# Kernel optimization log

Hardware: AMD Instinct MI355X
Metric: run time of the kernel (lower is better)

The kernel has to match this reference:

```python
import jax, jax.numpy as jnp
from jax import lax

D_MODEL = 2048
BATCH = 4
SEQ = 2048
DEPTH = 4
DEC_BATCH = 16
DEC_SEQ = 64
PAST_LEN = 4096


CONV_DIM = D_MODEL // 4
CONV_WIDTH = 31
POOL_DIM = D_MODEL // 4
POOL_WINDOWS = (2, 4, 8, 16)
POOL_GROUPS = len(POOL_WINDOWS)
POOL_GROUP_DIM = POOL_DIM // POOL_GROUPS
POOL_MAX = max(POOL_WINDOWS)
RWKV_DIM = D_MODEL // 2
HEAD_SIZE = 64
RWKV_HEADS = RWKV_DIM // HEAD_SIZE
DECAY_LORA = 64
AAA_LORA = 64
GATE_LORA = 64
RWKV_PROJ = 3 * RWKV_DIM + DECAY_LORA + AAA_LORA + GATE_LORA
MIX_DIM = CONV_DIM + POOL_DIM + RWKV_DIM
IN_PROJ = 2 * CONV_DIM + POOL_DIM + RWKV_PROJ
D_FF = -(-(8 * D_MODEL) // (3 * 256)) * 256

RMS_EPS = 1e-6
LN_EPS = 1e-5
GN_EPS = 64e-5


def rms_norm(x, g):
    xf = x.astype(jnp.float32)
    y = xf * lax.rsqrt(jnp.mean(xf * xf, axis=-1, keepdims=True) + RMS_EPS)
    return (y * g.astype(jnp.float32)).astype(x.dtype)


def conv_mixer(z, hist, conv_w, conv_b, ln_g, ln_b):
    val, gate = jnp.split(z, 2, axis=-1)
    u = val * jax.nn.sigmoid(gate)
    u_pad = jnp.concatenate([hist.astype(u.dtype), u], axis=1)
    h = lax.conv_general_dilated(u_pad, conv_w[:, None, :].astype(u.dtype), window_strides=(1,),
                                 padding='VALID', dimension_numbers=('NWC', 'WIO', 'NWC'),
                                 feature_group_count=CONV_DIM) + conv_b
    hf = h.astype(jnp.float32)
    mu = jnp.mean(hf, axis=-1, keepdims=True)
    var = jnp.mean(jnp.square(hf - mu), axis=-1, keepdims=True)
    hn = (hf - mu) * lax.rsqrt(var + LN_EPS) * ln_g.astype(jnp.float32) + ln_b.astype(jnp.float32)
    out = jax.nn.silu(hn).astype(z.dtype)
    return out, u_pad[:, -(CONV_WIDTH - 1):]


def pool_mixer(p, hist, start_pos, pool_w, pool_scale):
    B, L, _ = p.shape
    p_pad = jnp.concatenate([hist.astype(p.dtype), p], axis=1)
    pf = p_pad.astype(jnp.float32)
    csum = jnp.concatenate([jnp.zeros_like(pf[:, :1]), jnp.cumsum(pf, axis=1)], axis=1)
    end = csum[:, POOL_MAX:]
    pos = start_pos + jnp.arange(L)
    means = []
    for gi, w in enumerate(POOL_WINDOWS):
        sl = slice(gi * POOL_GROUP_DIM, (gi + 1) * POOL_GROUP_DIM)
        begin = csum[:, POOL_MAX - w:POOL_MAX - w + L, sl]
        cnt = jnp.minimum(w, pos + 1).astype(jnp.float32)[None, :, None]
        means.append((end[..., sl] - begin) / cnt)
    d = (jnp.concatenate(means, axis=-1) - pf[:, POOL_MAX - 1:]).astype(p.dtype)
    d = jnp.einsum('blgc,gcd->blgd', d.reshape(B, L, POOL_GROUPS, POOL_GROUP_DIM), pool_w)
    out = d.reshape(B, L, POOL_DIM) * pool_scale
    return out, p_pad[:, -(POOL_MAX - 1):]


def rwkv_mixer(q, shift_prev, wkv_state, mu, w0, w_up, a0, a_up, g_up, k_k, k_a, r_k, gn_g, gn_b):
    B, L, _ = q.shape
    H, N = RWKV_HEADS, HEAD_SIZE
    f32 = jnp.float32
    q_prev = jnp.concatenate([shift_prev.astype(q.dtype), q[:, :-1]], axis=1)
    qs = q + (q_prev - q) * mu
    c0 = 3 * RWKV_DIM
    r, k, v, w_lo, a_lo, g_lo = jnp.split(
        qs, [RWKV_DIM, 2 * RWKV_DIM, c0, c0 + DECAY_LORA, c0 + DECAY_LORA + AAA_LORA], axis=-1)
    w = -jax.nn.softplus(-(w0 + jnp.tanh(w_lo) @ w_up).astype(f32)) - 0.5
    decay = jnp.exp(-jnp.exp(w))
    a = jax.nn.sigmoid((a0 + a_lo @ a_up).astype(f32))
    g = jax.nn.sigmoid(g_lo) @ g_up
    hd = lambda t: t.astype(f32).reshape(B, L, H, N)
    r, k, v, decay, a = hd(r), hd(k), hd(v), hd(decay), hd(a)
    kk = k * k_k.astype(f32).reshape(H, N)
    kk = kk * lax.rsqrt(jnp.maximum(jnp.sum(kk * kk, axis=-1, keepdims=True), 1e-24))
    k = k * (1.0 + (a - 1.0) * k_a.astype(f32).reshape(H, N))

    def step(S, inp):
        r_t, w_t, k_t, v_t, kk_t, a_t = inp
        sa = jnp.einsum('bhij,bhj->bhi', S, -kk_t)
        S = (S * w_t[:, :, None, :] + sa[..., None] * (kk_t * a_t)[:, :, None, :]
             + v_t[..., None] * k_t[:, :, None, :])
        return S, jnp.einsum('bhij,bhj->bhi', S, r_t)

    xs = tuple(jnp.moveaxis(t, 1, 0) for t in (r, decay, k, v, kk, a))
    S_final, y = lax.scan(step, wkv_state.astype(f32), xs)
    y = jnp.moveaxis(y, 0, 1)
    ym = jnp.mean(y, axis=-1, keepdims=True)
    yv = jnp.mean(jnp.square(y - ym), axis=-1, keepdims=True)
    yn = (y - ym) * lax.rsqrt(yv + GN_EPS) * gn_g.astype(f32).reshape(H, N) + gn_b.astype(f32).reshape(H, N)
    bonus = jnp.sum(r * k * r_k.astype(f32), axis=-1, keepdims=True) * v
    out = (yn + bonus).reshape(B, L, RWKV_DIM).astype(q.dtype) * g
    return out, q[:, -1:], S_final


def trunk(x, cache_conv, cache_pool, state_shift, state_wkv, start_pos,
          norm_mix, w_in, conv_w, conv_b, conv_ln_g, conv_ln_b, pool_w, pool_scale,
          shift_mu, decay_w0, decay_up, iclr_a0, iclr_up, gate_up, k_k, k_a, r_k, gn_g, gn_b,
          w_out, norm_ffn, ffn_gate, ffn_up, ffn_down, norm_final):
    conv_list, pool_list, shift_list, wkv_list = [], [], [], []
    for l in range(DEPTH):
        h = rms_norm(x, norm_mix[l])
        z = h @ w_in[l]
        z_conv, z_pool, z_rwkv = jnp.split(z, [2 * CONV_DIM, 2 * CONV_DIM + POOL_DIM], axis=-1)
        o_conv, c_new = conv_mixer(z_conv, cache_conv[l], conv_w[l], conv_b[l], conv_ln_g[l], conv_ln_b[l])
        o_pool, p_new = pool_mixer(z_pool, cache_pool[l], start_pos, pool_w[l], pool_scale[l])
        o_rwkv, s_new, S_new = rwkv_mixer(z_rwkv, state_shift[l], state_wkv[l], shift_mu[l], decay_w0[l],
                                          decay_up[l], iclr_a0[l], iclr_up[l], gate_up[l], k_k[l], k_a[l],
                                          r_k[l], gn_g[l], gn_b[l])
        x = x + jnp.concatenate([o_conv, o_pool, o_rwkv], axis=-1) @ w_out[l]
        h = rms_norm(x, norm_ffn[l])
        x = x + (jax.nn.silu(h @ ffn_gate[l]) * (h @ ffn_up[l])) @ ffn_down[l]
        conv_list.append(c_new)
        pool_list.append(p_new)
        shift_list.append(s_new)
        wkv_list.append(S_new)
    y = rms_norm(x, norm_final)
    return (y, jnp.stack(conv_list), jnp.stack(pool_list), jnp.stack(shift_list), jnp.stack(wkv_list))


def setup_inputs(seed: int = 0) -> dict:
    key = jax.random.key(seed)
    ks = iter(jax.random.split(key, 40))
    nrm = lambda shape, s: jax.random.normal(next(ks), shape, jnp.float32) * s
    uni = lambda shape, lo, hi: jax.random.uniform(next(ks), shape, jnp.float32, lo, hi)
    H, N = RWKV_HEADS, HEAD_SIZE
    return {
        'x_prompt': nrm((BATCH, SEQ, D_MODEL), 1.0),
        'x_sample': nrm((DEC_BATCH, DEC_SEQ, D_MODEL), 1.0),
        'cache_conv': nrm((DEPTH, DEC_BATCH, CONV_WIDTH - 1, CONV_DIM), 0.5),
        'cache_pool': nrm((DEPTH, DEC_BATCH, POOL_MAX - 1, POOL_DIM), 1.0),
        'state_shift': nrm((DEPTH, DEC_BATCH, 1, RWKV_PROJ), 1.0),
        'state_wkv': nrm((DEPTH, DEC_BATCH, H, N, N), 0.5),
        'norm_mix': 1.0 + nrm((DEPTH, D_MODEL), 0.05),
        'w_in': nrm((DEPTH, D_MODEL, IN_PROJ), D_MODEL ** -0.5),
        'conv_w': nrm((DEPTH, CONV_WIDTH, CONV_DIM), CONV_WIDTH ** -0.5),
        'conv_b': nrm((DEPTH, CONV_DIM), 0.02),
        'conv_ln_g': 1.0 + nrm((DEPTH, CONV_DIM), 0.05),
        'conv_ln_b': nrm((DEPTH, CONV_DIM), 0.02),
        'pool_w': nrm((DEPTH, POOL_GROUPS, POOL_GROUP_DIM, POOL_GROUP_DIM), POOL_GROUP_DIM ** -0.5),
        'pool_scale': uni((DEPTH, POOL_DIM), 0.5, 1.5),
        'shift_mu': uni((DEPTH, RWKV_PROJ), 0.0, 1.0),
        'decay_w0': uni((DEPTH, RWKV_DIM), -5.0, 1.0),
        'decay_up': nrm((DEPTH, DECAY_LORA, RWKV_DIM), 0.1),
        'iclr_a0': nrm((DEPTH, RWKV_DIM), 0.1),
        'iclr_up': nrm((DEPTH, AAA_LORA, RWKV_DIM), AAA_LORA ** -0.5),
        'gate_up': nrm((DEPTH, GATE_LORA, RWKV_DIM), GATE_LORA ** -0.5),
        'k_k': 0.85 + nrm((DEPTH, RWKV_DIM), 0.05),
        'k_a': 1.0 + nrm((DEPTH, RWKV_DIM), 0.05),
        'r_k': nrm((DEPTH, H, N), 0.1),
        'gn_g': 1.0 + nrm((DEPTH, RWKV_DIM), 0.05),
        'gn_b': nrm((DEPTH, RWKV_DIM), 0.02),
        'w_out': nrm((DEPTH, MIX_DIM, D_MODEL), MIX_DIM ** -0.5),
        'norm_ffn': 1.0 + nrm((DEPTH, D_MODEL), 0.05),
        'ffn_gate': nrm((DEPTH, D_MODEL, D_FF), D_MODEL ** -0.5),
        'ffn_up': nrm((DEPTH, D_MODEL, D_FF), D_MODEL ** -0.5),
        'ffn_down': nrm((DEPTH, D_FF, D_MODEL), D_FF ** -0.5),
        'norm_final': 1.0 + nrm((D_MODEL,), 0.05),
    }


def reference(x_prompt, x_sample, cache_conv, cache_pool, state_shift, state_wkv,
              norm_mix, w_in, conv_w, conv_b, conv_ln_g, conv_ln_b, pool_w, pool_scale,
              shift_mu, decay_w0, decay_up, iclr_a0, iclr_up, gate_up, k_k, k_a, r_k, gn_g, gn_b,
              w_out, norm_ffn, ffn_gate, ffn_up, ffn_down, norm_final):
    weights = (norm_mix, w_in, conv_w, conv_b, conv_ln_g, conv_ln_b, pool_w, pool_scale,
               shift_mu, decay_w0, decay_up, iclr_a0, iclr_up, gate_up, k_k, k_a, r_k, gn_g, gn_b,
               w_out, norm_ffn, ffn_gate, ffn_up, ffn_down, norm_final)
    bp = x_prompt.shape[0]
    dt = x_prompt.dtype
    zc = jnp.zeros((DEPTH, bp, CONV_WIDTH - 1, CONV_DIM), dt)
    zp = jnp.zeros((DEPTH, bp, POOL_MAX - 1, POOL_DIM), dt)
    zs = jnp.zeros((DEPTH, bp, 1, RWKV_PROJ), dt)
    zw = jnp.zeros((DEPTH, bp, RWKV_HEADS, HEAD_SIZE, HEAD_SIZE), jnp.float32)
    y_prompt, p_conv, p_pool, p_shift, p_wkv = trunk(x_prompt, zc, zp, zs, zw, 0, *weights)
    y_sample, s_conv, s_pool, s_shift, s_wkv = trunk(x_sample, cache_conv, cache_pool, state_shift,
                                                     state_wkv, PAST_LEN, *weights)
    return (y_prompt, y_sample, p_conv, p_pool, p_shift, p_wkv, s_conv, s_pool, s_shift, s_wkv)
```

## Files before the change

### kernel.hip

```cpp
#include <hip/hip_runtime.h>
#include <hip/hip_cooperative_groups.h>
#include <cstdio>
#include <cstdint>
namespace cg = cooperative_groups;

namespace pg8 {
#define PG8_LAS __attribute__((address_space(3)))
typedef unsigned short bf16_t;
typedef short bf16x8 __attribute__((ext_vector_type(8)));
typedef float f32x4 __attribute__((ext_vector_type(4)));
typedef unsigned u32x4 __attribute__((ext_vector_type(4)));
constexpr int BM = 256, BK = 64, HALF = 128, HTB = HALF * BK * 2  , STAGE_BYTES = 8 * HTB, NXCD = 8, WGM = 8;

__host__ __device__ __forceinline__ int lds_byte(int r, int c) { const int st = (r >> 4) * 2 + (c >> 5), rr = r & 15, cc = c & 31, ob = rr * 64 + cc * 2; return st * 1024 + (ob ^ (((ob >> 9) & 1) << 5)); }
__host__ __device__ __forceinline__ void stage_rc(int b, int& R, int& C) { const int st = b / 1024, sb = b % 1024, swz = sb ^ (((sb >> 9) & 1) << 5); R = (st >> 1) * 16 + swz / 64; C = (st & 1) * 32 + (swz % 64) / 2; }
__host__ __device__ __forceinline__ int perm32(int rho) { const int n = rho >> 4, i = rho & 15; return 8 * (i >> 2) + 4 * n + (i & 3); }

struct Unit { int pm, pn, k0, nt, part; };
struct Gemm { const bf16_t* A; const bf16_t* Bt; int M, N, K; };

struct StaticOrder {
    int nM, nN, nwg, G, c, ntfull;
    __host__ __device__ void init(int M, int N, int K, int G_, int c_) { nM = M / BM; nN = N / BM; nwg = nM * nN; G = G_; c = c_; ntfull = K / BK; }
    __host__ __device__ __forceinline__ bool next(int i, Unit& u) const {
// ... 487 lines not shown
            else { const bf16* zr = Z + (size_t)(t0 + ii - 30) * NZ; pv[k] = bf2f(zr[c]); pg[k] = bf2f(zr[512 + c]); } }
#pragma unroll
        for (int k = 0; k < 31; ++k) { const int ii = hf * 31 + k;
            const float u = (ii < 30 && first) ? pv[k] : pv[k] * sigm(pg[k]);
            if (ii >= 32 && lastit) oc[(ii - 32) * 512 + c] = u;
#pragma unroll
            for (int oi = 0; oi < 32; ++oi) { const int j = ii - oi; if (j >= 0 && j <= 30) acc[oi] += w[j] * u; }
        }
    }
#pragma unroll
    for (int oi = 0; oi < 32; ++oi) lds[oi * 512 + c] = acc[oi];
    __syncthreads();
    const int wave = tid >> 6, lane = tid & 63;
    const f32x4 g0 = *(const f32x4*)(kp->in[10] + l * 512 + lane * 8), g1 = *(const f32x4*)(kp->in[10] + l * 512 + lane * 8 + 4);
    const f32x4 b0 = *(const f32x4*)(kp->in[11] + l * 512 + lane * 8), b1 = *(const f32x4*)(kp->in[11] + l * 512 + lane * 8 + 4);
#pragma unroll
    for (int q = 0; q < 4; ++q) {
        const int oi = wave * 4 + q;
        f32x4 a = *(const LAS f32x4*)(lds + oi * 512 + lane * 8), b = *(const LAS f32x4*)(lds + oi * 512 + lane * 8 + 4);
        const float mean = wave_sum((a.x + a.y) + (a.z + a.w) + (b.x + b.y) + (b.z + b.w)) * (1.0f / 512.0f);
        a = a - mean; b = b - mean;
        const float var = wave_sum((a.x * a.x + a.y * a.y) + (a.z * a.z + a.w * a.w) + (b.x * b.x + b.y * b.y) + (b.z * b.z + b.w * b.w)) * (1.0f / 512.0f);
        const float rstd = __builtin_amdgcn_rsqf(var + LN_EPS);
        a = a * rstd * g0 + b0; b = b * rstd * g1 + b1;
        float o[8] = {a.x, a.y, a.z, a.w, b.x, b.y, b.z, b.w};
#pragma unroll
        for (int k = 0; k < 8; ++k) o[k] = o[k] * sigm(o[k]);
        u32x4 wv; wv.x = pk2(o[0], o[1]); wv.y = pk2(o[2], o[3]); wv.z = pk2(o[4], o[5]); wv.w = pk2(o[6], o[7]);
        *(u32x4*)(MIX + (size_t)(t0 + oi) * D + lane * 8) = wv;
    }
    __syncthreads();
}
__device__ __forceinline__ void pool_item(KP kp, int l, int item, LAS unsigned char* ldsb, int tid_in) {
    const int tid = launder_v(tid_in);
    const bf16* Z = (const bf16*)(kp->ws + WS_Z); bf16* MIX = (bf16*)(kp->ws + WS_MIX);
    LAS float* pp = (LAS float*)ldsb;
    LAS bf16* db = (LAS bf16*)(ldsb + 47 * 512 * 4);
    const int t0 = item * 32;
    int s, tau0, Ls; bool prompt;
    if (t0 < TP) { s = t0 >> 11; tau0 = t0 & 2047; Ls = 2048; prompt = true; } else { s = (t0 - TP) >> 6; tau0 = (t0 - TP) & 63; Ls = 64; prompt = false; }
    const int c = tid;
    const bool first = (tau0 == 0), lastit = (tau0 + 32 == Ls);
    float* op = prompt ? kp->out + O_POOL_P + (size_t)((l * 4 + s) * 15) * 512 : kp->out + O_POOL_S + (size_t)((l * 16 + s) * 15) * 512;
    const float* cp = kp->in[3] + (size_t)((l * 16 + s) * 15) * 512;
    {
        float pvl[47];
#pragma unroll
        for (int ii = 0; ii < 47; ++ii) {
            if (ii < 15 && first) pvl[ii] = prompt ? 0.f : cp[ii * 512 + c];
            else pvl[ii] = bf2f(Z[(size_t)(t0 + ii - 15) * NZ + 1024 + c]);
        }
#pragma unroll
        for (int ii = 0; ii < 47; ++ii) {
            pp[ii * 512 + c] = pvl[ii];
            if (ii >= 32 && lastit) op[(ii - 32) * 512 + c] = pvl[ii];
        }
    }
    const int gi = c >> 7, w = 2 << gi;
    for (int oi = 0; oi < 32; ++oi) {
        float sum = 0.f;
        for (int k = 0; k < w; ++k) sum += pp[(oi + 15 - k) * 512 + c];
        const int cnt = prompt ? min(w, tau0 + oi + 1) : w;
        const float d = sum * __builtin_amdgcn_rcpf((float)cnt) - pp[(oi + 15) * 512 + c];
        db[oi * 520 + c] = (bf16)f2bf(d);
    }
    __syncthreads();
    const int lane = tid & 63, wave = tid >> 6, n16 = lane & 15, q = lane >> 4, g = wave >> 1, nh = wave & 1;
    const bf16* WT = (const bf16*)(kp->ws + WS_POOLW) + (size_t)g * 128 * 128;
    bfx8 Bf[4][4];
#pragma unroll
    for (int nt = 0; nt < 4; ++nt)
#pragma unroll
        for (int ks = 0; ks < 4; ++ks) Bf[nt][ks] = *(const bfx8*)(WT + (size_t)(nh * 64 + nt * 16 + n16) * 128 + ks * 32 + q * 8);
    float scale[4];
#pragma unroll
    for (int nt = 0; nt < 4; ++nt) scale[nt] = kp->in[13][l * 512 + g * 128 + nh * 64 + nt * 16 + n16];
#pragma unroll
    for (int mt = 0; mt < 2; ++mt) {
        bfx8 Af[4];
#pragma unroll
        for (int ks = 0; ks < 4; ++ks) Af[ks] = *(const LAS bfx8*)(db + (mt * 16 + n16) * 520 + g * 128 + ks * 32 + q * 8);
        f32x4 acc[4];
#pragma unroll
        for (int nt = 0; nt < 4; ++nt) { acc[nt] = (f32x4){0.f, 0.f, 0.f, 0.f};
#pragma unroll
            for (int ks = 0; ks < 4; ++ks) acc[nt] = __builtin_amdgcn_mfma_f32_16x16x32_bf16(Af[ks], Bf[nt][ks], acc[nt], 0, 0, 0); }
#pragma unroll
        for (int nt = 0; nt < 4; ++nt)
#pragma unroll
            for (int r = 0; r < 4; ++r) MIX[(size_t)(t0 + mt * 16 + 4 * q + r) * D + 512 + g * 128 + nh * 64 + nt * 16 + n16] = (bf16)f2bf(acc[nt][r] * scale[nt]);
    }
    __syncthreads();
}
__device__ __forceinline__ void prep_item(KP kp, int l, int item, LAS unsigned char* ldsb, int tid_in) {
    const int tid = launder_v(tid_in);
    const bf16* Z = (const bf16*)(kp->ws + WS_Z);
    float* SC = (float*)(kp->ws + WS_SC); float* G = (float*)(kp->ws + WS_G); float* RK = (float*)(kp->ws + WS_RK);
    const bf16* UPT = (const bf16*)(kp->ws + WS_UPS);
    LAS bf16* lo = (LAS bf16*)ldsb;
    const int t0 = item * 16;
    int s, tau0, Ls; bool prompt;
    if (t0 < TP) { s = t0 >> 11; tau0 = t0 & 2047; Ls = 2048; prompt = true; } else { s = (t0 - TP) >> 6; tau0 = (t0 - TP) & 63; Ls = 64; prompt = false; }
    const float* mu = kp->in[14] + (size_t)l * RP;
    const float* ssh = kp->in[4] + (size_t)(l * 16 + s) * RP;
    {
        float qv[6], qp[6], mq[6];
#pragma unroll
        for (int k = 0; k < 6; ++k) { const int e = tid + k * NTHR, tok = e / 192, col = e % 192, zc = 3072 + col, t = t0 + tok, tau = tau0 + tok;
            qv[k] = bf2f(Z[(size_t)t * NZ + ZQ + zc]);
            qp[k] = tau > 0 ? bf2f(Z[(size_t)(t - 1) * NZ + ZQ + zc]) : (prompt ? 0.f : ssh[zc]);
            mq[k] = mu[zc]; }
#pragma unroll
        for (int k = 0; k < 6; ++k) { const int e = tid + k * NTHR, tok = e / 192, col = e % 192;
            const float qs = qv[k] + (qp[k] - qv[k]) * mq[k];
            const float val = col < 64 ? (1.0f - 2.0f * __builtin_amdgcn_rcpf(1.0f + __expf(2.0f * qs))) : (col < 128 ? qs : sigm(qs));
            lo[((col >> 6) * 16 + tok) * 72 + (col & 63)] = (bf16)f2bf(val); }
    }
    __syncthreads();
    const int lane = tid & 63, wave = tid >> 6, n16 = lane & 15, q = lane >> 4;
#pragma unroll 1
    for (int hh = 0; hh < 2; ++hh) {
        const int h = wave * 2 + hh;
        f32x4 acc[3][4];
#pragma unroll
        for (int m = 0; m < 3; ++m) {
            bfx8 Af[2], Bf[4][2];
#pragma unroll
            for (int ks = 0; ks < 2; ++ks) Af[ks] = *(const LAS bfx8*)(lo + (m * 16 + n16) * 72 + ks * 32 + q * 8);
#pragma unroll
            for (int i = 0; i < 4; ++i)
#pragma unroll
                for (int ks = 0; ks < 2; ++ks) Bf[i][ks] = *(const bfx8*)(UPT + (size_t)(m * RD + h * 64 + i * 16 + n16) * 64 + ks * 32 + q * 8);
#pragma unroll
            for (int i = 0; i < 4; ++i) { acc[m][i] = (f32x4){0.f, 0.f, 0.f, 0.f};
#pragma unroll
                for (int ks = 0; ks < 2; ++ks) acc[m][i] = __builtin_amdgcn_mfma_f32_16x16x32_bf16(Af[ks], Bf[i][ks], acc[m][i], 0, 0, 0); }
        }
        float mur[4], muk[4], muv[4], w0c[4], a0c[4], kkc[4], kac[4], rkc[4], sr[4], sk[4], sv[4];
#pragma unroll
        for (int i = 0; i < 4; ++i) { const int c = h * 64 + i * 16 + n16;
            mur[i] = mu[c]; muk[i] = mu[RD + c]; muv[i] = mu[2 * RD + c];
            w0c[i] = kp->in[15][l * RD + c]; a0c[i] = kp->in[17][l * RD + c]; kkc[i] = kp->in[20][l * RD + c]; kac[i] = kp->in[21][l * RD + c]; rkc[i] = kp->in[22][l * RD + c];
            sr[i] = prompt ? 0.f : ssh[c]; sk[i] = prompt ? 0.f : ssh[RD + c]; sv[i] = prompt ? 0.f : ssh[2 * RD + c]; }
        float zc_[4][4][3], zp_[4][4][3];
#pragma unroll
        for (int r = 0; r < 4; ++r) {
            const int tok = 4 * q + r, t = t0 + tok, tau = tau0 + tok;
            const bf16* zr = Z + (size_t)t * NZ + ZQ;
#pragma unroll
            for (int i = 0; i < 4; ++i) { const int c = h * 64 + i * 16 + n16;
                zc_[r][i][0] = bf2f(zr[c]); zc_[r][i][1] = bf2f(zr[RD + c]); zc_[r][i][2] = bf2f(zr[2 * RD + c]);
                if (tau > 0) { zp_[r][i][0] = bf2f(zr[c - NZ]); zp_[r][i][1] = bf2f(zr[RD + c - NZ]); zp_[r][i][2] = bf2f(zr[2 * RD + c - NZ]); } else { zp_[r][i][0] = sr[i]; zp_[r][i][1] = sk[i]; zp_[r][i][2] = sv[i]; } }
        }
#pragma unroll
        for (int r = 0; r < 4; ++r) {
            const int tok = 4 * q + r, t = t0 + tok;
            float rv[4], kv[4], vv[4], av[4], dv[4], kk[4];
            float skk = 0.f;
#pragma unroll
            for (int i = 0; i < 4; ++i) { const int c = h * 64 + i * 16 + n16;
                float rr = zc_[r][i][0], k = zc_[r][i][1], v = zc_[r][i][2];
                rr += (zp_[r][i][0] - rr) * mur[i]; k += (zp_[r][i][1] - k) * muk[i]; v += (zp_[r][i][2] - v) * muv[i];
                const float xw = -(w0c[i] + acc[0][i][r]);
                const float sp = fmaxf(xw, 0.f) + __logf(1.0f + __expf(-fabsf(xw)));
                dv[i] = __expf(-__expf(-sp - 0.5f));
                av[i] = sigm(a0c[i] + acc[1][i][r]);
                rv[i] = rr; kv[i] = k; vv[i] = v; kk[i] = k * kkc[i]; skk += kk[i] * kk[i];
                G[(size_t)t * RD + c] = acc[2][i][r];
                }
            skk = rowsum16(skk);
            const float rinv = __builtin_amdgcn_rsqf(fmaxf(skk, 1e-24f));
            float srk = 0.f;
#pragma unroll
            for (int i = 0; i < 4; ++i) {
                const float kkn = kk[i] * rinv, kpv = kv[i] * (1.0f + (av[i] - 1.0f) * kac[i]), bb = kkn * av[i];
                srk += rv[i] * kpv * rkc[i];
                float* sc = SC + sc_off(t, h) + i * 16 + n16;
                sc[0] = dv[i]; sc[64] = kkn; sc[128] = bb; sc[192] = kpv; sc[256] = rv[i]; sc[320] = vv[i];
            }
            srk = rowsum16(srk);
            if (n16 == 0) RK[t * NH + h] = srk;
        }
    }
    if (tau0 + 16 == Ls) {
        float* osh = prompt ? kp->out + O_SHIFT_P + (size_t)(l * 4 + s) * RP : kp->out + O_SHIFT_S + (size_t)(l * 16 + s) * RP;
        const bf16* zr = Z + (size_t)(t0 + 15) * NZ + ZQ;
        for (int e = tid; e < RP; e += NTHR) osh[e] = bf2f(zr[e]);
    }
    __syncthreads();
}

__device__ __forceinline__ void sc_issue(f32x4 (&r)[4], const LAS f32x4* o, int c) {
    if (c < 4) {
#pragma unroll
        for (int i = 0; i < 4; ++i) r[i] = o[16 + 4 * c + i];
    } else { const int j = c - 4; r[0] = o[j]; r[1] = o[32 + j]; r[2] = o[48 + j]; r[3] = o[64 + j]; }
}
template <int MODE>
__device__ __forceinline__ void scan_run(const float* SC, int tg0, int nsteps, int h, LAS float* wl  , int lane,
                                         const float* Sinit, float* Y, float* GB, float* Sout, float* PQout) {
    constexpr int GS = 4, NCH = 20;
    f32x2 S[32];
    f32x2 P[(MODE == 3) ? 32 : 1];
    if (MODE == 3) {
        const int ln = launder_v(lane);
#pragma unroll
        for (int j = 0; j < 32; ++j) { S[j] = (f32x2){0.f, 0.f}; P[j] = (f32x2){(2 * j == ln) ? 1.f : 0.f, (2 * j + 1 == ln) ? 1.f : 0.f}; }
    } else {
#pragma unroll
        for (int j = 0; j < 16; ++j) { const f32x4 v = ((const f32x4*)(Sinit + lane * 64))[j]; S[2 * j] = (f32x2){v.x, v.y}; S[2 * j + 1] = (f32x2){v.z, v.w}; }
    }
#define SC_STAGE(g, buf) do { const float* rec_ = SC + sc_off(tg0 + (g) * GS, h) + lane * 4; \
        _Pragma("unroll") for (int k_ = 0; k_ < 6; ++k_) __builtin_amdgcn_global_load_lds((const unsigned*)(rec_ + k_ * 256), (LAS unsigned*)(wl + (buf) * GS * SCR + k_ * 256), 16, 0, 0); } while (0)
    SC_STAGE(0, 0);
    const int ngroups = nsteps / GS;
    for (int g = 0; g < ngroups; ++g) {
        asm volatile("s_waitcnt vmcnt(0)" ::: "memory");
        if (g + 1 < ngroups) SC_STAGE(g + 1, (g + 1) & 1);
        const LAS float* wb = wl + (g & 1) * GS * SCR;
        f32x4 R[4][4];
#pragma unroll
        for (int q = 0; q < 3; ++q) sc_issue(R[q & 3], (const LAS f32x4*)(wb + (q / NCH) * SCR), q % NCH);
        __builtin_amdgcn_sched_barrier(0);
#pragma unroll
        for (int s = 0; s < GS; ++s) {
            f32x2 d2a = (f32x2){0.f, 0.f}, y2a = (f32x2){0.f, 0.f};
            f32x2 e2a = (f32x2){0.f, 0.f}, g2a = (f32x2){0.f, 0.f};
            f32x2 sa2 = (f32x2){0.f, 0.f}, sp2 = (f32x2){0.f, 0.f};
            const float vs = wb[s * SCR + 320 + lane];
            const f32x2 v2 = (f32x2){vs, vs};
#pragma unroll
            for (int c = 0; c < NCH; ++c) {
                const int q = s * NCH + c, qn = q + 3;
                if (qn < GS * NCH) sc_issue(R[qn & 3], (const LAS f32x4*)(wb + (qn / NCH) * SCR), qn % NCH);
                __builtin_amdgcn_sched_barrier(0);
                f32x4 (&r)[4] = R[q & 3];
                if (c < 4) {
#pragma unroll
                    for (int i = 0; i < 4; ++i) { const int j = 4 * c + i; d2a += S[2 * j] * (f32x2){r[i].x, r[i].y}; d2a += S[2 * j + 1] * (f32x2){r[i].z, r[i].w};
                        if (MODE == 3) { e2a += P[2 * j] * (f32x2){r[i].x, r[i].y}; e2a += P[2 * j + 1] * (f32x2){r[i].z, r[i].w}; } }
                    if (c == 3) { const f32x2 d2 = d2a; const float sa = -(d2.x + d2.y); sa2 = (f32x2){sa, sa};
                        if (MODE == 3) { const f32x2 e2 = e2a; const float sp = -(e2.x + e2.y); sp2 = (f32x2){sp, sp}; } }
                } else {
                    const int j = c - 4;
                    f32x2 t0 = v2 * (f32x2){r[2].x, r[2].y}; t0 = sa2 * (f32x2){r[1].x, r[1].y} + t0; S[2 * j] = S[2 * j] * (f32x2){r[0].x, r[0].y} + t0;
                    f32x2 t1 = v2 * (f32x2){r[2].z, r[2].w}; t1 = sa2 * (f32x2){r[1].z, r[1].w} + t1; S[2 * j + 1] = S[2 * j + 1] * (f32x2){r[0].z, r[0].w} + t1;
                    y2a += S[2 * j] * (f32x2){r[3].x, r[3].y}; y2a += S[2 * j + 1] * (f32x2){r[3].z, r[3].w};
                    if (MODE == 3) {
                        const f32x2 u0 = sp2 * (f32x2){r[1].x, r[1].y}, u1 = sp2 * (f32x2){r[1].z, r[1].w};
                        P[2 * j] = P[2 * j] * (f32x2){r[0].x, r[0].y} + u0; P[2 * j + 1] = P[2 * j + 1] * (f32x2){r[0].z, r[0].w} + u1;
                        g2a += P[2 * j] * (f32x2){r[3].x, r[3].y}; g2a += P[2 * j + 1] * (f32x2){r[3].z, r[3].w};
                    }
                }
                __builtin_amdgcn_sched_barrier(0);
            }
            { const f32x2 y2 = y2a; Y[(size_t)(tg0 + g * GS + s) * RD + h * 64 + lane] = y2.x + y2.y; }
            if (MODE == 3) { const f32x2 g2 = g2a; GB[(size_t)(tg0 + g * GS + s) * RD + h * 64 + lane] = g2.x + g2.y; }
        }
        asm volatile("s_waitcnt lgkmcnt(0)" ::: "memory");
    }
#undef SC_STAGE
    if (MODE == 3) {
#pragma unroll
        for (int j = 0; j < 16; ++j) { ((f32x4*)PQout)[j * 64 + lane] = (f32x4){P[2 * j].x, P[2 * j].y, P[2 * j + 1].x, P[2 * j + 1].y};
                                       ((f32x4*)(PQout + 4096))[j * 64 + lane] = (f32x4){S[2 * j].x, S[2 * j].y, S[2 * j + 1].x, S[2 * j + 1].y}; }
    } else {
#pragma unroll
        for (int j = 0; j < 16; ++j) ((f32x4*)(Sout + lane * 64))[j] = (f32x4){S[2 * j].x, S[2 * j].y, S[2 * j + 1].x, S[2 * j + 1].y};
    }
}
template <int NMT>
__device__ __forceinline__ void ypost_task(KP kp, int l, const float* S0q  , int tg0, int h, int lane) {
    const float* GB = (const float*)(kp->ws + WS_GB); const float* Y = (const float*)(kp->ws + WS_Y); const float* SC = (const float*)(kp->ws + WS_SC);
    const float* G = (const float*)(kp->ws + WS_G); const float* RK = (const float*)(kp->ws + WS_RK); bf16* MIX = (bf16*)(kp->ws + WS_MIX);
    const int n = lane & 15, kq = lane >> 4;
    float Bv[4][16];
    if (S0q) {
#pragma unroll
        for (int nt = 0; nt < 4; ++nt)
#pragma unroll
            for (int ks = 0; ks < 16; ++ks) Bv[nt][ks] = S0q[(size_t)(ks * 64 + nt * 16 + n) * 4 + kq];
    }
    float gng[4], gnb[4];
#pragma unroll
    for (int nt = 0; nt < 4; ++nt) { gng[nt] = kp->in[23][l * RD + h * 64 + nt * 16 + n]; gnb[nt] = kp->in[24][l * RD + h * 64 + nt * 16 + n]; }
#pragma unroll 1
    for (int mt = 0; mt < NMT; ++mt) {
        const int tb = tg0 + mt * 16;
        float Av[16];
        if (S0q) { const float* grow = GB + (size_t)(tb + n) * RD + h * 64 + kq;
#pragma unroll
            for (int ks = 0; ks < 16; ++ks) Av[ks] = grow[ks * 4]; }
        f32x4 acc[4]; float vv[4][4], gg[4][4], rk[4];
#pragma unroll
        for (int r = 0; r < 4; ++r) { const int t = tb + 4 * kq + r; rk[r] = RK[t * NH + h];
#pragma unroll
            for (int nt = 0; nt < 4; ++nt) { acc[nt][r] = Y[(size_t)t * RD + h * 64 + nt * 16 + n]; vv[nt][r] = SC[sc_off(t, h) + 320 + nt * 16 + n]; gg[nt][r] = G[(size_t)t * RD + h * 64 + nt * 16 + n]; } }
        if (S0q) {
#pragma unroll
            for (int ks = 0; ks < 16; ++ks)
#pragma unroll
                for (int nt = 0; nt < 4; ++nt) acc[nt] = __builtin_amdgcn_mfma_f32_16x16x4f32(Av[ks], Bv[nt][ks], acc[nt], 0, 0, 0);
        }
#pragma unroll
        for (int r = 0; r < 4; ++r) {
            const int t = tb + 4 * kq + r;
            const float mean = rowsum16((acc[0][r] + acc[1][r]) + (acc[2][r] + acc[3][r])) * (1.0f / 64.0f);
            float d[4], qq = 0.f;
#pragma unroll
            for (int nt = 0; nt < 4; ++nt) { d[nt] = acc[nt][r] - mean; qq += d[nt] * d[nt]; }
            const float rstd = __builtin_amdgcn_rsqf(rowsum16(qq) * (1.0f / 64.0f) + GN_EPS);
#pragma unroll
            for (int nt = 0; nt < 4; ++nt) { const float o = ((d[nt] * rstd * gng[nt] + gnb[nt]) + rk[r] * vv[nt][r]) * gg[nt][r];
                MIX[(size_t)t * D + 1024 + h * 64 + nt * 16 + n] = (bf16)f2bf(o); }
        }
    }
}
__device__ __forceinline__ void combine_chain(const float* PQ, float* S0, float* Sfin, LAS unsigned char* lds, int tid, int wave, int lane) {
    constexpr int LDA = 66, LDB = 80;
    LAS float* Sl = (LAS float*)lds;
    LAS float* Pl = (LAS float*)(lds + 2 * 64 * LDA * 4);
    const int n = lane & 15, kq = lane >> 4, ib = wave >> 1, n0 = 32 * (wave & 1);
    for (int e = tid; e < 64 * LDA; e += NTHR) Sl[e] = 0.f;
    { const f32x4* Pc = (const f32x4*)PQ;
      for (int e = tid; e < 1024; e += NTHR) *(LAS f32x4*)(Pl + (e & 63) * LDB + (e >> 6) * 4) = Pc[e]; }
    f32x4 qn[2];
#pragma unroll
    for (int t = 0; t < 2; ++t)
#pragma unroll
        for (int r = 0; r < 4; ++r) { const int i = 16 * ib + 4 * kq + r, col = n0 + 16 * t + n; qn[t][r] = PQ[4096 + (size_t)((col >> 2) * 64 + i) * 4 + (col & 3)]; }
    for (int c = 0; c < NC; ++c) {
        f32x4 acc[2] = {qn[0], qn[1]};
        if (c + 1 < NC) { const float* Qn = PQ + (size_t)((c + 1) * 2 + 1) * 4096;
#pragma unroll
            for (int t = 0; t < 2; ++t)
#pragma unroll
                for (int r = 0; r < 4; ++r) { const int i = 16 * ib + 4 * kq + r, col = n0 + 16 * t + n; qn[t][r] = Qn[(size_t)((col >> 2) * 64 + i) * 4 + (col & 3)]; } }
        f32x4 pn0 = (f32x4){0.f, 0.f, 0.f, 0.f}, pn1 = pn0;
        if (c + 1 < NC) { const f32x4* Pn = (const f32x4*)(PQ + (size_t)((c + 1) * 2) * 4096); pn0 = Pn[tid]; pn1 = Pn[tid + 512]; }
        __syncthreads();
        const LAS float* sa = Sl + (c & 1) * 64 * LDA + (16 * ib + n) * LDA + kq;
        const LAS float* pb = Pl + (c & 1) * 64 * LDB + kq * LDB + n0 + n;
#pragma unroll
        for (int ks = 0; ks < 16; ++ks) {
            const float av = sa[4 * ks], b0 = pb[4 * ks * LDB], b1 = pb[4 * ks * LDB + 16];
            acc[0] = __builtin_amdgcn_mfma_f32_16x16x4f32(av, b0, acc[0], 0, 0, 0);
            acc[1] = __builtin_amdgcn_mfma_f32_16x16x4f32(av, b1, acc[1], 0, 0, 0);
        }
        if (c + 1 < NC) {
            LAS float* sn = Sl + ((c + 1) & 1) * 64 * LDA; float* So = S0 + (size_t)(c + 1) * 4096;
#pragma unroll
            for (int t = 0; t < 2; ++t)
#pragma unroll
                for (int r = 0; r < 4; ++r) { const int i = 16 * ib + 4 * kq + r, col = n0 + 16 * t + n;
                    sn[i * LDA + col] = acc[t][r]; So[(size_t)((col >> 2) * 64 + i) * 4 + (col & 3)] = acc[t][r]; }
            LAS float* pnl = Pl + ((c + 1) & 1) * 64 * LDB;
            *(LAS f32x4*)(pnl + (tid & 63) * LDB + (tid >> 6) * 4) = pn0; *(LAS f32x4*)(pnl + (tid & 63) * LDB + ((tid + 512) >> 6) * 4) = pn1;
        } else {
#pragma unroll
            for (int t = 0; t < 2; ++t)
#pragma unroll
                for (int r = 0; r < 4; ++r) Sfin[(16 * ib + 4 * kq + r) * 64 + n0 + 16 * t + n] = acc[t][r];
        }
    }
    __syncthreads();
}

__global__ void __launch_bounds__(NTHR, 2) fwd_mega(Params p) {
    extern __shared__ __attribute__((aligned(16))) unsigned char lds_raw[];
    LAS unsigned char* lds = (LAS unsigned char*)lds_raw;
    const int wave0 = __builtin_amdgcn_readfirstlane((int)threadIdx.x >> 6);
    volatile LAS unsigned* MISC = (volatile LAS unsigned*)(lds + 131072);
    if (threadIdx.x < 16) MISC[threadIdx.x] = 0u;
    __syncthreads();
    const XcdBarrier xbar = xcd_barrier_post((unsigned*)p.ws + 4096, MISC, (int)threadIdx.x);
    cg::this_grid().sync();

#pragma unroll 1
    for (int l = 0; l < DEPTH; ++l) {
        for (int rep = 0; rep < REP_CVT; ++rep) { PH_BEGIN();
#ifndef NO_CVT
          if (l == 0) convert_weights(kp, 0, (LAS float*)(lds + wave * 16384), gw, ngw, lane);
#endif
#ifndef NO_NORM
          float* X = (float*)(ws + WS_X); bf16* XN = (bf16*)(ws + WS_XN);
          if (l == 0) norm_rows(kp->in[0], kp->in[1], kp->in[6], X, XN, nullptr, nullptr, gw, ngw, lane);
          else norm_rows(X, X + (size_t)TP * D, kp->in[6] + l * D, nullptr, XN, nullptr, (const float*)(ws + WS_PART), gw, ngw, lane);
#endif
        }
        GSYNC();
#ifndef NO_GEMM1
        _Pragma("unroll 1") for (int rg = 0; rg < REP_G1; ++rg) { PH_BEGIN(); pg8::Gemm g{(const bf16*)(ws + WS_XN), (const bf16*)(ws + WS_WIN + ((l & 1) ? (WS_W2 - WS_WIN) : 0)), T, NZ, D}; pg8::StaticOrder S; S.init(T, NZ, D, nb, bid); pg8::EpiStoreBf16 E{(bf16*)(ws + WS_Z), NZ};
          pg8::gemm_phase<pg8::EpiStoreBf16, pg8::StaticOrder, true, true>(lds, g, S, E, tid); }
#endif
        GSYNC();
        for (int rep = 0; rep < REP_MIXA; ++rep) { PH_BEGIN();
          if (rep) __syncthreads();
          for (int it = bid; it < 1152; it += nb) {
#ifndef NO_PREP
            if (it < 576) _Pragma("unroll 1") for (int r_ = 0; r_ < REP_PREP; ++r_) prep_item(kp, l, it, lds, tid);
#endif
#ifndef NO_POOL
            if (it >= 576 && it < 864) _Pragma("unroll 1") for (int r_ = 0; r_ < REP_POOL; ++r_) pool_item(kp, l, it - 576, lds, tid);
#endif
#ifndef NO_CONV
            if (it >= 864) _Pragma("unroll 1") for (int r_ = 0; r_ < REP_CONV; ++r_) conv_item(kp, l, it - 864, (LAS float*)lds, tid);
#endif
          }
        }
        GSYNC();
#ifndef NO_SCAN
        for (int rep = 0; rep < REP_SCAN; ++rep) {
        if (rep) GSYNC();
        for (int rp = 0; rp < REP_P1; ++rp) { PH_BEGIN();
            const float* SC = (const float*)(ws + WS_SC); float* Y = (float*)(ws + WS_Y); float* PQ = (float*)(ws + WS_PQ); float* GB = (float*)(ws + WS_GB);
            LAS float* wl = (LAS float*)(lds + wave * 12288);
            if (wave >= 5 && l + 1 < DEPTH) convert_weights(kp, l + 1, (LAS float*)(lds + 98304 + (wave - 5) * 8448), bid * 3 + (wave - 5), nb * 3, lane);
            for (int task = wave * nb + bid; task < 64 * NC + 256; task += NWAVES * nb) {
                if (task < 64 * NC) {
                    const int ch = task / NC, c = task % NC, s = ch >> 4, h = ch & 15;
                    scan_run<3>(SC, s * 2048 + c * CL, CL, h, wl, lane, nullptr, Y, GB, nullptr, PQ + (size_t)((ch * NC + c) * 2) * 4096);
                } else {
                    const int ch = task - 64 * NC, b = ch >> 4, h = ch & 15;
                    scan_run<1>(SC, TP + b * 64, 64, h, wl, lane, kp->in[5] + (size_t)((l * 16 + b) * NH + h) * 4096, Y, nullptr, kp->out + O_WKV_S + (size_t)((l * 16 + b) * NH + h) * 4096, nullptr);
                }
            }
        }
        GSYNC();
        for (int rp = 0; rp < REP_CB; ++rp) { PH_BEGIN();
            for (int ch = bid; ch < 64; ch += nb) { const int s = ch >> 4, h = ch & 15;
                combine_chain((const float*)(ws + WS_PQ) + (size_t)ch * NC * 2 * 4096, (float*)(ws + WS_S0) + (size_t)ch * NC * 4096, kp->out + O_WKV_P + (size_t)((l * 4 + s) * NH + h) * 4096, lds, tid, wave, lane); }
        }
        GSYNC();
        _Pragma("unroll 1") for (int ry = 0; ry < REP_YP; ++ry) { PH_BEGIN();
            const float* S0 = (const float*)(ws + WS_S0);
            constexpr int UPC = CL / 64, NPU = 64 * NC * UPC;
            for (int u = wave * nb + bid; u < NPU + 256; u += NWAVES * nb) {
                if (u < NPU) { const int task = u / UPC, hf = u % UPC, ch = task / NC, c = task % NC, s = ch >> 4, h = ch & 15;
                    ypost_task<4>(kp, l, c == 0 ? nullptr : S0 + (size_t)(ch * NC + c) * 4096, s * 2048 + c * CL + hf * 64, h, lane); }
                else { const int ch = u - NPU, b = ch >> 4, h = ch & 15; ypost_task<4>(kp, l, nullptr, TP + b * 64, h, lane); }
            }
        }
        }
#endif
        GSYNC();
#ifndef NO_GEMM2
        { PH_BEGIN(); pg8::Gemm g{(const bf16*)(ws + WS_MIX), (const bf16*)(ws + WS_WOUT + ((l & 1) ? (WS_W2 - WS_WIN) : 0)), T, D, D}; pg8::TailOrder S; S.init(D, D, nb, bid); pg8::EpiResAdd E{(float*)(ws + WS_X), D, (float*)(ws + WS_PART)};
          pg8::gemm_phase<pg8::EpiResAdd, pg8::TailOrder, true, true>(lds, g, S, E, tid); }
#endif
        GSYNC();
#ifndef NO_NORM
        _Pragma("unroll 1") for (int rn = 0; rn < REP_N2; ++rn) { PH_BEGIN(); float* X = (float*)(ws + WS_X); norm_rows(X, X + (size_t)TP * D, kp->in[26] + l * D, nullptr, (bf16*)(ws + WS_XN), nullptr, rn == 0 ? (const float*)(ws + WS_PART) : nullptr, gw, ngw, lane); }
#endif
        GSYNC();
#ifndef NO_GEMM3
        _Pragma("unroll 1") for (int rg = 0; rg < REP_G3; ++rg) { PH_BEGIN(); pg8::Gemm g{(const bf16*)(ws + WS_XN), (const bf16*)(ws + WS_WGU + ((l & 1) ? (WS_W2 - WS_WIN) : 0)), T, NGU, D}; pg8::StaticOrder S; S.init(T, NGU, D, nb, bid); pg8::EpiSwiGLU E{(bf16*)(ws + WS_ACT), FF};
          pg8::gemm_phase<pg8::EpiSwiGLU, pg8::StaticOrder, true, true>(lds, g, S, E, tid); }
#endif
        GSYNC();
#ifndef NO_GEMM4
        _Pragma("unroll 1") for (int rt = 0; rt < REP_T4; ++rt) { PH_BEGIN(); pg8::Gemm g{(const bf16*)(ws + WS_ACT), (const bf16*)(ws + WS_WDN + ((l & 1) ? (WS_W2 - WS_WIN) : 0)), T, D, FF}; pg8::TailOrder S; S.init(D, FF, nb, bid, rt); pg8::EpiResAdd E{(float*)(ws + WS_X), D, (float*)(ws + WS_PART)};
          pg8::gemm_phase<pg8::EpiResAdd, pg8::TailOrder, true, true>(lds, g, S, E, tid); }
#endif
        GSYNC();
    }
#ifndef NO_NORM
    { PH_BEGIN(); float* X = (float*)(ws + WS_X); norm_rows(X, X + (size_t)TP * D, kp->in[30], nullptr, nullptr, kp->out + O_Y, (const float*)(ws + WS_PART), gw, ngw, lane); }
#endif
}

extern "C" void kernel_launch(void* const* d_in, const int* in_sizes, int n_in, void* d_out, int out_size, void* d_ws, size_t ws_size, hipStream_t stream) {
    static int grid = 0;
    if (grid == 0) {
        if (n_in != 31 || (size_t)out_size != O_END || ws_size < WS_END) { fprintf(stderr, "kernel_launch: unexpected shapes: n_in %d out %d ws %zu (need %zu)\n", n_in, out_size, ws_size, (size_t)WS_END); grid = -1; return; }
        int dev = 0, cus = 0, per_cu = 0;
        hipGetDevice(&dev);
        hipDeviceGetAttribute(&cus, hipDeviceAttributeMultiprocessorCount, dev);
        if (hipFuncSetAttribute((const void*)fwd_mega, hipFuncAttributeMaxDynamicSharedMemorySize, LDS_BYTES) != hipSuccess) { fprintf(stderr, "kernel_launch: hipFuncSetAttribute failed\n"); grid = -1; return; }
        hipOccupancyMaxActiveBlocksPerMultiprocessor(&per_cu, (const void*)fwd_mega, NTHR, LDS_BYTES);
        (void)hipGetLastError();
        if (per_cu < 1) { fprintf(stderr, "kernel_launch: occupancy query says %d blocks per CU\n", per_cu); per_cu = 1; }
        grid = cus * 1;
    }
    if (grid < 0) return;
    Params p{};
    for (int i = 0; i < 31; ++i) p.in[i] = (const float*)d_in[i];
    p.out = (float*)d_out; p.ws = (unsigned char*)d_ws;
    if (hipMemsetAsync(d_ws, 0, 65536, stream) != hipSuccess) { fprintf(stderr, "kernel_launch: memset failed\n"); return; }
    void* args[] = {&p};
    hipError_t e = hipLaunchCooperativeKernel((const void*)fwd_mega, dim3(grid), dim3(NTHR), args, LDS_BYTES, stream);
    if (e != hipSuccess) fprintf(stderr, "cooperative launch failed: %s (grid %d)\n", hipGetErrorString(e), grid);
}
```

Measured before the change: 5.700 ms.

## Rescale WKV scan records by cumulative decay to drop per-step state multiply

Precomputes cumulative decay products over each 16-token block and stores scan records pre-scaled by the cumulative decay (and its reciprocal), so the inner WKV scan recurrence becomes pure FMA accumulation without the per-step elementwise decay multiply; the state is rescaled by the block decay once every 16 steps. It also halves the y-post task granularity from 64 to 32 tokens to spread work over more waves. The reciprocal of accumulated decay products can lose precision or overflow when decays are small.

```diff
diff --git a/kernel.hip b/kernel.hip
--- a/kernel.hip
+++ b/kernel.hip
@@ -663,20 +663,36 @@
                 zc_[r][i][0] = bf2f(zr[c]); zc_[r][i][1] = bf2f(zr[RD + c]); zc_[r][i][2] = bf2f(zr[2 * RD + c]);
                 if (tau > 0) { zp_[r][i][0] = bf2f(zr[c - NZ]); zp_[r][i][1] = bf2f(zr[RD + c - NZ]); zp_[r][i][2] = bf2f(zr[2 * RD + c - NZ]); } else { zp_[r][i][0] = sr[i]; zp_[r][i][1] = sk[i]; zp_[r][i][2] = sv[i]; } }
         }
+        float dv[4][4], av[4][4];
+#pragma unroll
+        for (int r = 0; r < 4; ++r)
+#pragma unroll
+            for (int i = 0; i < 4; ++i) {
+                const float xw = -(w0c[i] + acc[0][i][r]);
+                const float sp = fmaxf(xw, 0.f) + __logf(1.0f + __expf(-fabsf(xw)));
+                dv[r][i] = __expf(-__expf(-sp - 0.5f));
+                av[r][i] = sigm(a0c[i] + acc[1][i][r]);
+            }
+        float wpre[4];
+        { const int lnx = (int)__builtin_amdgcn_mbcnt_hi(~0u, __builtin_amdgcn_mbcnt_lo(~0u, (unsigned)launder_v(0)));
+#pragma unroll
+          for (int i = 0; i < 4; ++i) {
+            const float gq = (dv[0][i] * dv[1][i]) * (dv[2][i] * dv[3][i]);
+            const float g0 = __builtin_bit_cast(float, __builtin_amdgcn_ds_bpermute(((lnx & 15)) << 2, __builtin_bit_cast(int, gq)));
+            const float g1 = __builtin_bit_cast(float, __builtin_amdgcn_ds_bpermute(((lnx & 15) + 16) << 2, __builtin_bit_cast(int, gq)));
+            const float g2 = __builtin_bit_cast(float, __builtin_amdgcn_ds_bpermute(((lnx & 15) + 32) << 2, __builtin_bit_cast(int, gq)));
+            wpre[i] = (q > 0 ? g0 : 1.0f) * (q > 1 ? g1 : 1.0f) * (q > 2 ? g2 : 1.0f); } }
 #pragma unroll
         for (int r = 0; r < 4; ++r) {
             const int tok = 4 * q + r, t = t0 + tok;
-            float rv[4], kv[4], vv[4], av[4], dv[4], kk[4];
+            float rv[4], kv[4], vv[4], kk[4], wex[4], win[4];
             float skk = 0.f;
 #pragma unroll
             for (int i = 0; i < 4; ++i) { const int c = h * 64 + i * 16 + n16;
                 float rr = zc_[r][i][0], k = zc_[r][i][1], v = zc_[r][i][2];
                 rr += (zp_[r][i][0] - rr) * mur[i]; k += (zp_[r][i][1] - k) * muk[i]; v += (zp_[r][i][2] - v) * muv[i];
-                const float xw = -(w0c[i] + acc[0][i][r]);
-                const float sp = fmaxf(xw, 0.f) + __logf(1.0f + __expf(-fabsf(xw)));
-                dv[i] = __expf(-__expf(-sp - 0.5f));
-                av[i] = sigm(a0c[i] + acc[1][i][r]);
                 rv[i] = rr; kv[i] = k; vv[i] = v; kk[i] = k * kkc[i]; skk += kk[i] * kk[i];
+                wex[i] = wpre[i]; win[i] = wpre[i] * dv[r][i]; wpre[i] = win[i];
                 G[(size_t)t * RD + c] = acc[2][i][r];
                 }
             skk = rowsum16(skk);
@@ -684,10 +700,11 @@
             float srk = 0.f;
 #pragma unroll
             for (int i = 0; i < 4; ++i) {
-                const float kkn = kk[i] * rinv, kpv = kv[i] * (1.0f + (av[i] - 1.0f) * kac[i]), bb = kkn * av[i];
+                const float kkn = kk[i] * rinv, kpv = kv[i] * (1.0f + (av[r][i] - 1.0f) * kac[i]), bb = kkn * av[r][i];
                 srk += rv[i] * kpv * rkc[i];
+                const float iw = __builtin_amdgcn_rcpf(win[i]);
                 float* sc = SC + sc_off(t, h) + i * 16 + n16;
-                sc[0] = dv[i]; sc[64] = kkn; sc[128] = bb; sc[192] = kpv; sc[256] = rv[i]; sc[320] = vv[i];
+                sc[0] = wex[i] * kkn; sc[64] = bb * iw; sc[128] = kpv * iw; sc[192] = win[i] * rv[i]; sc[256] = vv[i]; sc[320] = win[i];
             }
             srk = rowsum16(srk);
             if (n16 == 0) RK[t * NH + h] = srk;
@@ -704,8 +721,8 @@
 __device__ __forceinline__ void sc_issue(f32x4 (&r)[4], const LAS f32x4* o, int c) {
     if (c < 4) {
 #pragma unroll
-        for (int i = 0; i < 4; ++i) r[i] = o[16 + 4 * c + i];
-    } else { const int j = c - 4; r[0] = o[j]; r[1] = o[32 + j]; r[2] = o[48 + j]; r[3] = o[64 + j]; }
+        for (int i = 0; i < 4; ++i) r[i] = o[4 * c + i];
+    } else { const int j = c - 4; r[1] = o[16 + j]; r[2] = o[32 + j]; r[3] = o[48 + j]; }
 }
 template <int MODE>
 __device__ __forceinline__ void scan_run(const float* SC, int tg0, int nsteps, int h, LAS float* wl  , int lane,
@@ -738,7 +755,7 @@
             f32x2 d2a = (f32x2){0.f, 0.f}, y2a = (f32x2){0.f, 0.f};
             f32x2 e2a = (f32x2){0.f, 0.f}, g2a = (f32x2){0.f, 0.f};
             f32x2 sa2 = (f32x2){0.f, 0.f}, sp2 = (f32x2){0.f, 0.f};
-            const float vs = wb[s * SCR + 320 + lane];
+            const float vs = wb[s * SCR + 256 + lane];
             const f32x2 v2 = (f32x2){vs, vs};
 #pragma unroll
             for (int c = 0; c < NCH; ++c) {
@@ -754,12 +771,11 @@
                         if (MODE == 3) { const f32x2 e2 = e2a; const float sp = -(e2.x + e2.y); sp2 = (f32x2){sp, sp}; } }
                 } else {
                     const int j = c - 4;
-                    f32x2 t0 = v2 * (f32x2){r[2].x, r[2].y}; t0 = sa2 * (f32x2){r[1].x, r[1].y} + t0; S[2 * j] = S[2 * j] * (f32x2){r[0].x, r[0].y} + t0;
-                    f32x2 t1 = v2 * (f32x2){r[2].z, r[2].w}; t1 = sa2 * (f32x2){r[1].z, r[1].w} + t1; S[2 * j + 1] = S[2 * j + 1] * (f32x2){r[0].z, r[0].w} + t1;
+                    S[2 * j] = sa2 * (f32x2){r[1].x, r[1].y} + S[2 * j]; S[2 * j] = v2 * (f32x2){r[2].x, r[2].y} + S[2 * j];
+                    S[2 * j + 1] = sa2 * (f32x2){r[1].z, r[1].w} + S[2 * j + 1]; S[2 * j + 1] = v2 * (f32x2){r[2].z, r[2].w} + S[2 * j + 1];
                     y2a += S[2 * j] * (f32x2){r[3].x, r[3].y}; y2a += S[2 * j + 1] * (f32x2){r[3].z, r[3].w};
                     if (MODE == 3) {
-                        const f32x2 u0 = sp2 * (f32x2){r[1].x, r[1].y}, u1 = sp2 * (f32x2){r[1].z, r[1].w};
-                        P[2 * j] = P[2 * j] * (f32x2){r[0].x, r[0].y} + u0; P[2 * j + 1] = P[2 * j + 1] * (f32x2){r[0].z, r[0].w} + u1;
+                        P[2 * j] = sp2 * (f32x2){r[1].x, r[1].y} + P[2 * j]; P[2 * j + 1] = sp2 * (f32x2){r[1].z, r[1].w} + P[2 * j + 1];
                         g2a += P[2 * j] * (f32x2){r[3].x, r[3].y}; g2a += P[2 * j + 1] * (f32x2){r[3].z, r[3].w};
                     }
                 }
@@ -768,6 +784,13 @@
             { const f32x2 y2 = y2a; Y[(size_t)(tg0 + g * GS + s) * RD + h * 64 + lane] = y2.x + y2.y; }
             if (MODE == 3) { const f32x2 g2 = g2a; GB[(size_t)(tg0 + g * GS + s) * RD + h * 64 + lane] = g2.x + g2.y; }
         }
+        if ((g & 3) == 3) {
+            const LAS f32x4* wq = (const LAS f32x4*)(wb + (GS - 1) * SCR + 320);
+#pragma unroll
+            for (int j = 0; j < 16; ++j) { const f32x4 w4 = wq[j];
+                S[2 * j] = S[2 * j] * (f32x2){w4.x, w4.y}; S[2 * j + 1] = S[2 * j + 1] * (f32x2){w4.z, w4.w};
+                if (MODE == 3) { P[2 * j] = P[2 * j] * (f32x2){w4.x, w4.y}; P[2 * j + 1] = P[2 * j + 1] * (f32x2){w4.z, w4.w}; } }
+        }
         asm volatile("s_waitcnt lgkmcnt(0)" ::: "memory");
     }
 #undef SC_STAGE
@@ -806,7 +829,7 @@
 #pragma unroll
         for (int r = 0; r < 4; ++r) { const int t = tb + 4 * kq + r; rk[r] = RK[t * NH + h];
 #pragma unroll
-            for (int nt = 0; nt < 4; ++nt) { acc[nt][r] = Y[(size_t)t * RD + h * 64 + nt * 16 + n]; vv[nt][r] = SC[sc_off(t, h) + 320 + nt * 16 + n]; gg[nt][r] = G[(size_t)t * RD + h * 64 + nt * 16 + n]; } }
+            for (int nt = 0; nt < 4; ++nt) { acc[nt][r] = Y[(size_t)t * RD + h * 64 + nt * 16 + n]; vv[nt][r] = SC[sc_off(t, h) + 256 + nt * 16 + n]; gg[nt][r] = G[(size_t)t * RD + h * 64 + nt * 16 + n]; } }
         if (S0q) {
 #pragma unroll
             for (int ks = 0; ks < 16; ++ks)
@@ -945,11 +968,11 @@
         GSYNC();
         _Pragma("unroll 1") for (int ry = 0; ry < REP_YP; ++ry) { PH_BEGIN();
             const float* S0 = (const float*)(ws + WS_S0);
-            constexpr int UPC = CL / 64, NPU = 64 * NC * UPC;
-            for (int u = wave * nb + bid; u < NPU + 256; u += NWAVES * nb) {
+            constexpr int UPC = CL / 32, NPU = 64 * NC * UPC;
+            for (int u = wave * nb + bid; u < NPU + 512; u += NWAVES * nb) {
                 if (u < NPU) { const int task = u / UPC, hf = u % UPC, ch = task / NC, c = task % NC, s = ch >> 4, h = ch & 15;
-                    ypost_task<4>(kp, l, c == 0 ? nullptr : S0 + (size_t)(ch * NC + c) * 4096, s * 2048 + c * CL + hf * 64, h, lane); }
-                else { const int ch = u - NPU, b = ch >> 4, h = ch & 15; ypost_task<4>(kp, l, nullptr, TP + b * 64, h, lane); }
+                    ypost_task<2>(kp, l, c == 0 ? nullptr : S0 + (size_t)(ch * NC + c) * 4096, s * 2048 + c * CL + hf * 32, h, lane); }
+                else { const int ch = (u - NPU) >> 1, hf = (u - NPU) & 1, b = ch >> 4, h = ch & 15; ypost_task<2>(kp, l, nullptr, TP + b * 64 + hf * 32, h, lane); }
             }
         }
         }
```

After: 5.572 ms. 1.02x faster.
